# Optimization experiments

Measured on AMD Instinct MI355X. Metric: run time of the kernel, lower is better.

## Reference

```python
import math
import jax, jax.numpy as jnp
from jax import lax

D_MODEL = 4096
BATCH = 1
SEQ = 8192
DEPTH = 1
DEC_BATCH = 16
DEC_SEQ = 16

CHUNK = 64
D_MIX = D_MODEL
D_MLSTM = D_MIX // 2
D_S5 = D_MIX - D_MLSTM
M_HEADS = 4
M_DV = D_MLSTM // M_HEADS
M_DQK = M_DV // 2
CONV_W = 4
S5_GROUP = 16
S5_GROUPS = D_S5 // S5_GROUP
S5_STATE = 64
D_FF = ((8 * D_MODEL // 3 + 255) // 256) * 256
D_IN = 3 * D_MLSTM + D_S5 + 2 * M_HEADS
RMS_EPS = 1e-6


def rmsnorm(x, g):
    xf = x.astype(jnp.float32)
    y = xf * lax.rsqrt(jnp.mean(xf * xf, axis=-1, keepdims=True) + RMS_EPS)
    return (y * g.astype(jnp.float32)).astype(x.dtype)


def swiglu(x, w_gate, w_up, w_down):
    return (jax.nn.silu(x @ w_gate) * (x @ w_up)) @ w_down


def causal_conv(u, buf, w, b):
    L = u.shape[1]
    xp = jnp.concatenate([buf.astype(u.dtype), u], axis=1)
    y = b + xp[:, 0:L] * w[0]
    for j in range(1, CONV_W):
        y = y + xp[:, j:j + L] * w[j]
    return y, xp[:, L:]


def to_chunks(a, lc):
    bsz, nh, L = a.shape[:3]
    a = a.reshape((bsz, nh, L // lc, lc) + a.shape[3:])
    return jnp.moveaxis(a, 2, 0)


def from_chunks(a):
    a = jnp.moveaxis(a, 0, 2)
    return a.reshape((a.shape[0], a.shape[1], a.shape[2] * a.shape[3]) + a.shape[4:])


def mlstm_chunk(carry, inp):
    c0, n0, m0 = carry
    q, k, v, ig, lf = inp
    lc = q.shape[2]
    b = jnp.cumsum(lf, axis=-1)
    causal = jnp.tril(jnp.ones((lc, lc), dtype=bool))
    log_d = jnp.where(causal, b[..., :, None] - b[..., None, :] + ig[..., None, :], -jnp.inf)
    inter = b + m0[..., None]
    m_t = jnp.maximum(inter, jnp.max(log_d, axis=-1))
    s = jnp.einsum('bhtd,bhsd->bhts', q, k) * jnp.exp(log_d - m_t[..., None])
    w_inter = jnp.exp(inter - m_t)
    num = w_inter[..., None] * jnp.einsum('bhtd,bhde->bhte', q, c0) + jnp.einsum('bhts,bhse->bhte', s, v)
    den = w_inter * jnp.einsum('bhtd,bhd->bht', q, n0) + jnp.sum(s, axis=-1)
    h = num / jnp.maximum(jnp.abs(den), jnp.exp(-m_t))[..., None]
    b_last = b[..., -1]
    log_w = b_last[..., None] - b + ig
    m_new = jnp.maximum(b_last + m0, jnp.max(log_w, axis=-1))
    w = jnp.exp(log_w - m_new[..., None])
    decay = jnp.exp(b_last + m0 - m_new)
    c_new = decay[..., None, None] * c0 + jnp.einsum('bhs,bhsd,bhse->bhde', w, k, v)
    n_new = decay[..., None] * n0 + jnp.einsum('bhs,bhsd->bhd', w, k)
    return (c_new, n_new, m_new), h


def mlstm(q, k, v, ig, lf, c0, n0, m0):
    lc = min(CHUNK, q.shape[2])
    xs = (to_chunks(q, lc), to_chunks(k, lc), to_chunks(v, lc), to_chunks(ig, lc), to_chunks(lf, lc))
    (c, n, m), h = lax.scan(mlstm_chunk, (c0, n0, m0), xs)
    return from_chunks(h), c, n, m


def complex_combine(e1, e2):
    a1r, a1i, b1r, b1i = e1
    a2r, a2i, b2r, b2i = e2
    return (a1r * a2r - a1i * a2i,
            a1r * a2i + a1i * a2r,
            a2r * b1r - a2i * b1i + b2r,
            a2r * b1i + a2i * b1r + b2i)


def s5_discretize(a_re, a_im, log_dt, b_re, b_im):
    dt = jnp.exp(log_dt)[:, None]
    mag = jnp.exp(a_re * dt)
    ab_re = mag * jnp.cos(a_im * dt)
    ab_im = mag * jnp.sin(a_im * dt)
    den = a_re * a_re + a_im * a_im
    inv_re = a_re / den
    inv_im = -a_im / den
    f_re = ab_re - 1.0
    f_im = ab_im
    q_re = f_re * inv_re - f_im * inv_im
    q_im = f_re * inv_im + f_im * inv_re
    bb_re = q_re[..., None] * b_re - q_im[..., None] * b_im
    bb_im = q_re[..., None] * b_im + q_im[..., None] * b_re
    return ab_re, ab_im, bb_re, bb_im


def s5_scan(u, h_re, h_im, ab_re, ab_im, bb_re, bb_im, c_re, c_im, d):
    bsz, L = u.shape[:2]
    lc = min(CHUNK, L)
    uc = jnp.moveaxis(u.reshape(bsz, L // lc, lc, S5_GROUPS, S5_GROUP), 1, 0)

    def step(carry, u_c):
        hr, hi = carry
        bu_re = jnp.einsum('blgj,gpj->blgp', u_c, bb_re)
        bu_im = jnp.einsum('blgj,gpj->blgp', u_c, bb_im)
        bu_re = bu_re.at[:, 0].add(ab_re * hr - ab_im * hi)
        bu_im = bu_im.at[:, 0].add(ab_re * hi + ab_im * hr)
        a_r = jnp.broadcast_to(ab_re, bu_re.shape)
        a_i = jnp.broadcast_to(ab_im, bu_re.shape)
        _, _, sr, si = lax.associative_scan(complex_combine, (a_r, a_i, bu_re, bu_im), axis=1)
        y = (jnp.einsum('blgp,gjp->blgj', sr, c_re) - jnp.einsum('blgp,gjp->blgj', si, c_im)
             + d * u_c)
        return (sr[:, -1], si[:, -1]), y

    (hr, hi), y = lax.scan(step, (h_re, h_im), uc)
    y = jnp.moveaxis(y, 0, 1).reshape(bsz, L, D_S5)
    return y, hr, hi


def layer(x, m_c, m_n, m_m, conv_buf, s5_re, s5_im, p):
    dt = x.dtype
    bsz, L, _ = x.shape
    f32 = jnp.float32
    h = rmsnorm(x, p['ff1_norm_pre'])
    x = x + 0.5 * rmsnorm(swiglu(h, p['ff1_w_gate'], p['ff1_w_up'], p['ff1_w_down']), p['ff1_norm_post'])
    h = rmsnorm(x, p['mix_norm_pre'])
    proj = h @ p['w_in']
    u_m, v, o, u_s, ig, fg = jnp.split(
        proj, [D_MLSTM, 2 * D_MLSTM, 3 * D_MLSTM, 3 * D_MLSTM + D_S5, 3 * D_MLSTM + D_S5 + M_HEADS], axis=-1)
    cv, conv_new = causal_conv(u_m, conv_buf, p['mlstm_conv_w'], p['mlstm_conv_b'])
    cv = jax.nn.silu(cv).reshape(bsz, L, M_HEADS, M_DV)
    q = jnp.einsum('blhd,hde->bhle', cv, p['mlstm_w_q']).astype(f32)
    k = jnp.einsum('blhd,hde->bhle', cv, p['mlstm_w_k']).astype(f32) * (M_DQK ** -0.5)
    vh = v.reshape(bsz, L, M_HEADS, M_DV).transpose(0, 2, 1, 3).astype(f32)
    ig = (ig + p['mlstm_b_i']).astype(f32).transpose(0, 2, 1)
    lf = jax.nn.log_sigmoid((fg + p['mlstm_b_f']).astype(f32)).transpose(0, 2, 1)
    hm, c_new, n_new, m_new = mlstm(q, k, vh, ig, lf, m_c.astype(f32), m_n.astype(f32), m_m.astype(f32))
    hm = rmsnorm(hm, p['mlstm_head_norm'][:, None, :])
    hm = hm.transpose(0, 2, 1, 3).reshape(bsz, L, D_MLSTM).astype(dt) * jax.nn.sigmoid(o)
    ab_re, ab_im, bb_re, bb_im = s5_discretize(
        p['s5_a_re'].astype(f32), p['s5_a_im'].astype(f32), p['s5_log_dt'].astype(f32),
        p['s5_b_re'].astype(f32), p['s5_b_im'].astype(f32))
    ys, sr_new, si_new = s5_scan(
        u_s.astype(f32).reshape(bsz, L, S5_GROUPS, S5_GROUP), s5_re.astype(f32), s5_im.astype(f32),
        ab_re, ab_im, bb_re, bb_im, p['s5_c_re'].astype(f32), p['s5_c_im'].astype(f32), p['s5_d'].astype(f32))
    g = jax.nn.gelu(ys)
    ys = (g * jax.nn.sigmoid(g @ p['s5_w_glu'].astype(f32) + p['s5_b_glu'].astype(f32))).astype(dt)
    mix = jnp.concatenate([hm, ys], axis=-1) @ p['w_out']
    x = x + rmsnorm(mix, p['mix_norm_post'])
    h = rmsnorm(x, p['ff2_norm_pre'])
    x = x + 0.5 * rmsnorm(swiglu(h, p['ff2_w_gate'], p['ff2_w_up'], p['ff2_w_down']), p['ff2_norm_post'])
    return x, c_new, n_new, m_new, conv_new, sr_new, si_new


def setup_inputs(seed: int = 0) -> dict:
    key = jax.random.key(seed)
    ks = jax.random.split(key, 40)
    f32 = jnp.float32

    def nrm(k, shape, scale):
        return jax.random.normal(k, shape, f32) * scale

    def gain(k, shape):
        return 1.0 + 0.01 * jax.random.normal(k, shape, f32)

    b_f = jnp.linspace(3.0, 6.0, M_HEADS, dtype=f32)[None, :] + nrm(ks[20], (DEPTH, M_HEADS), 0.1)
    a_im = jnp.pi * jnp.arange(S5_STATE, dtype=f32)[None, None, :] + nrm(ks[23], (DEPTH, S5_GROUPS, S5_STATE), 0.01)
    return {
        'x_prompt': nrm(ks[0], (BATCH, SEQ, D_MODEL), 1.0),
        'x_sample': nrm(ks[1], (DEC_BATCH, DEC_SEQ, D_MODEL), 1.0),
        'state_mlstm_C': nrm(ks[2], (DEPTH, DEC_BATCH, M_HEADS, M_DQK, M_DV), M_DQK ** -0.5),
        'state_mlstm_n': nrm(ks[3], (DEPTH, DEC_BATCH, M_HEADS, M_DQK), 1.0),
        'state_mlstm_m': nrm(ks[4], (DEPTH, DEC_BATCH, M_HEADS), 1.0),
        'cache_mlstm_conv': nrm(ks[5], (DEPTH, DEC_BATCH, CONV_W - 1, D_MLSTM), 1.0),
        'state_s5_re': nrm(ks[6], (DEPTH, DEC_BATCH, S5_GROUPS, S5_STATE), 0.5),
        'state_s5_im': nrm(ks[7], (DEPTH, DEC_BATCH, S5_GROUPS, S5_STATE), 0.5),
        'ff1_norm_pre': gain(ks[8], (DEPTH, D_MODEL)),
        'ff1_norm_post': gain(ks[9], (DEPTH, D_MODEL)),
        'ff1_w_gate': nrm(ks[10], (DEPTH, D_MODEL, D_FF), D_MODEL ** -0.5),
        'ff1_w_up': nrm(ks[11], (DEPTH, D_MODEL, D_FF), D_MODEL ** -0.5),
        'ff1_w_down': nrm(ks[12], (DEPTH, D_FF, D_MODEL), D_FF ** -0.5),
        'mix_norm_pre': gain(ks[13], (DEPTH, D_MODEL)),
        'w_in': nrm(ks[14], (DEPTH, D_MODEL, D_IN), D_MODEL ** -0.5),
        'mlstm_conv_w': nrm(ks[15], (DEPTH, CONV_W, D_MLSTM), CONV_W ** -0.5),
        'mlstm_conv_b': nrm(ks[16], (DEPTH, D_MLSTM), 0.01),
        'mlstm_w_q': nrm(ks[17], (DEPTH, M_HEADS, M_DV, M_DQK), M_DV ** -0.5),
        'mlstm_w_k': nrm(ks[18], (DEPTH, M_HEADS, M_DV, M_DQK), M_DV ** -0.5),
        'mlstm_b_i': nrm(ks[19], (DEPTH, M_HEADS), 0.1),
        'mlstm_b_f': b_f,
        'mlstm_head_norm': gain(ks[21], (DEPTH, M_HEADS, M_DV)),
        's5_a_re': -0.5 + nrm(ks[22], (DEPTH, S5_GROUPS, S5_STATE), 0.01),
        's5_a_im': a_im,
        's5_log_dt': jax.random.uniform(ks[24], (DEPTH, S5_GROUPS), f32, math.log(1e-3), math.log(1e-1)),
        's5_b_re': nrm(ks[25], (DEPTH, S5_GROUPS, S5_STATE, S5_GROUP), (2 * S5_GROUP) ** -0.5),
        's5_b_im': nrm(ks[26], (DEPTH, S5_GROUPS, S5_STATE, S5_GROUP), (2 * S5_GROUP) ** -0.5),
        's5_c_re': nrm(ks[27], (DEPTH, S5_GROUPS, S5_GROUP, S5_STATE), (2 * S5_STATE) ** -0.5),
        's5_c_im': nrm(ks[28], (DEPTH, S5_GROUPS, S5_GROUP, S5_STATE), (2 * S5_STATE) ** -0.5),
        's5_d': nrm(ks[29], (DEPTH, S5_GROUPS, S5_GROUP), 1.0),
        's5_w_glu': nrm(ks[30], (DEPTH, D_S5, D_S5), D_S5 ** -0.5),
        's5_b_glu': nrm(ks[31], (DEPTH, D_S5), 0.01),
        'w_out': nrm(ks[32], (DEPTH, D_MIX, D_MODEL), D_MIX ** -0.5),
        'mix_norm_post': gain(ks[33], (DEPTH, D_MODEL)),
        'ff2_norm_pre': gain(ks[34], (DEPTH, D_MODEL)),
        'ff2_norm_post': gain(ks[35], (DEPTH, D_MODEL)),
# ... rest of the reference not shown
```

## Files before the change

kernel.hip:

```cpp
#include <hip/hip_runtime.h>
#include <cstdio>
#include <cstdint>
#include <type_traits>

#define MK_ONE_LAUNCH 1
#ifndef PROBE_MASK
#define PROBE_MASK 0
#endif

#define GAS __attribute__((address_space(1)))
#define LAS __attribute__((address_space(3)))
#define CAS __attribute__((address_space(4)))
typedef unsigned short bf16;
typedef short bf16x8 __attribute__((ext_vector_type(8)));
typedef short s16x4 __attribute__((ext_vector_type(4)));
typedef float f32x4 __attribute__((ext_vector_type(4)));
typedef float f32x2 __attribute__((ext_vector_type(2)));
typedef unsigned u32x4 __attribute__((ext_vector_type(4)));
typedef unsigned u32x2 __attribute__((ext_vector_type(2)));
typedef int i32x4 __attribute__((ext_vector_type(4)));

constexpr int D = 4096, TP = 8192, T = 8448, DFF = 11008, DM = 2048, NH = 4, DV = 512, DQK = 256;
constexpr int NG = 128, NP = 64, NJ = 16;
constexpr int NSU = 48;
// ... 522 lines not shown
        bf16* WT = (bf16*)c.WT;
#pragma unroll
        for (int j = 0; j < 8; ++j) { const int n = (lane >> 3) + 8 * j; const LAS float* s = scr + (8 * cl) * 65 + n;
            u32x4 o; o.x = cvt_pk_bf16(s[0 * 65] * scale, s[1 * 65] * scale); o.y = cvt_pk_bf16(s[2 * 65] * scale, s[3 * 65] * scale);
            o.z = cvt_pk_bf16(s[4 * 65] * scale, s[5 * 65] * scale); o.w = cvt_pk_bf16(s[6 * 65] * scale, s[7 * 65] * scale);
            *(u32x4*)(WT + (size_t)(c.drow0 + n) * c.ldk + c.k0 + 8 * cl) = o; }
    } else {
        { const int r8 = lane >> 3, c8 = lane & 7;
#pragma unroll
          for (int i = 0; i < 16; ++i) { LAS float* d = scr + (8 * i + r8) * 33 + 4 * c8; d[0] = v[i].x; d[1] = v[i].y; d[2] = v[i].z; d[3] = v[i].w; } }
        asm volatile("s_waitcnt lgkmcnt(0)" ::: "memory");
        signed char* WT8 = (signed char*)c.WT;
#pragma unroll
        for (int j = 0; j < 4; ++j) { const int n = (lane >> 3) + 8 * j; const LAS float* s = scr + (16 * cl) * 33 + n;
            u32x4 o; o.x = q8x4(s[0 * 33] * scale, s[1 * 33] * scale, s[2 * 33] * scale, s[3 * 33] * scale); o.y = q8x4(s[4 * 33] * scale, s[5 * 33] * scale, s[6 * 33] * scale, s[7 * 33] * scale);
            o.z = q8x4(s[8 * 33] * scale, s[9 * 33] * scale, s[10 * 33] * scale, s[11 * 33] * scale); o.w = q8x4(s[12 * 33] * scale, s[13 * 33] * scale, s[14 * 33] * scale, s[15 * 33] * scale);
            *(u32x4*)(WT8 + (size_t)(c.drow0 + n) * c.ldk + c.k0 + 16 * cl) = o; }
    }
    asm volatile("s_waitcnt lgkmcnt(0)" ::: "memory");
}
__device__ __forceinline__ float wscale(Frame& F, int t) { return ((volatile LAS float*)(F.lds + LDS_MISC))[64 + t]; }
__device__ __forceinline__ void p0_stats(Frame& F) {
    LAS float* red = (LAS float*)F.lds;
#pragma unroll
    for (int t = 2; t < 5; ++t) {
        const float* W = F.in[t == 2 ? I_F2G : t == 3 ? I_F2U : I_F2D]; float s = 0.f;
        for (int i = F.tid; i < DFF / 4; i += NTHREADS) {
            const f32x4 v = (t < 4) ? *(const f32x4*)(W + (size_t)2048 * DFF + 4 * i) : *(const f32x4*)(W + (size_t)(4000 + 1000 * (i / 1024)) * D + 4 * (i % 1024)); s += (v.x * v.x + v.y * v.y) + (v.z * v.z + v.w * v.w); }
        s = wave_sum(s);
        __syncthreads();
        if (F.lane == 0) red[F.wave] = s;
        __syncthreads();
        if (F.tid == 0) { const float tot = ((red[0] + red[1]) + (red[2] + red[3])) + ((red[4] + red[5]) + (red[6] + red[7]));
            ((volatile LAS float*)(F.lds + LDS_MISC))[64 + t] = 6.0f * sqrtf(tot * (1.0f / DFF)) * (1.0f / 127.0f); }
    }
    __syncthreads();
}
__device__ __forceinline__ void rms_row_to_i8(const float* xrow, const float* gain, signed char* qrow, float* sa, int lane) {
    const f32x4* xr = (const f32x4*)xrow + lane; const f32x4* gr = (const f32x4*)gain + lane;
    f32x4 v[16]; float s = 0.f;
#pragma unroll
    for (int j = 0; j < 16; ++j) { v[j] = xr[64 * j]; s += (v[j].x * v[j].x + v[j].y * v[j].y) + (v[j].z * v[j].z + v[j].w * v[j].w); }
    const float r = rsqrtf(wave_sum(s) * (1.f / D) + EPS); float am = 0.f;
#pragma unroll
    for (int j = 0; j < 16; ++j) { const f32x4 gg = gr[64 * j]; v[j] = v[j] * r * gg; am = fmaxf(fmaxf(am, fmaxf(fabsf(v[j].x), fabsf(v[j].y))), fmaxf(fabsf(v[j].z), fabsf(v[j].w))); }
    am = fmaxf(wave_max(am), 1e-20f); const float inv = 127.0f / am;
    unsigned* o4 = (unsigned*)qrow + lane;
#pragma unroll
    for (int j = 0; j < 16; ++j) o4[64 * j] = q8x4(v[j].x * inv, v[j].y * inv, v[j].z * inv, v[j].w * inv);
    if (lane == 0) *sa = am * (1.0f / 127.0f);
}
__device__ __forceinline__ void rms_row_to_bf16(const float* xrow, const float* gain, bf16* orow, int lane) {
    const f32x4* xr = (const f32x4*)xrow + lane; const f32x4* gr = (const f32x4*)gain + lane;
    f32x4 v[16]; float s = 0.f;
#pragma unroll
    for (int j = 0; j < 16; ++j) { v[j] = xr[64 * j]; s += (v[j].x * v[j].x + v[j].y * v[j].y) + (v[j].z * v[j].z + v[j].w * v[j].w); }
    const float r = rsqrtf(wave_sum(s) * (1.f / D) + EPS);
    u32x2* o8 = (u32x2*)orow + lane;
// ... 128 lines not shown
            const u32x2* db = (const u32x2*)((const bf16*)dbuf + (size_t)m * D) + F.lane;
#pragma unroll
            for (int j = 0; j < 16; ++j) { const u32x2 w = __builtin_nontemporal_load(db + 64 * j); v[j] = (f32x4){bflo(w.x), bfhi(w.x), bflo(w.y), bfhi(w.y)}; }
        } else {
#pragma unroll
            for (int j = 0; j < 16; ++j) v[j] = ((const LAS f32x4*)F.lds)[64 * j + F.lane];
            ROWPASS_LOAD_X();
        }
#undef ROWPASS_LOAD_X
        f32x4 gq[8];
#pragma unroll
        for (int j = 0; j < 8; ++j) gq[j] = gp[64 * j];
#pragma unroll
        for (int j = 0; j < 16; ++j) s += (v[j].x * v[j].x + v[j].y * v[j].y) + (v[j].z * v[j].z + v[j].w * v[j].w);
        const float r = rsqrtf(wave_sum(s) * (1.f / D) + EPS) * scale; float s2 = 0.f;
        f32x4* yo = (f32x4*)(F.out + O_Y + (size_t)m * D) + F.lane;
#pragma unroll
        for (int j = 0; j < 16; ++j) { f32x4 x;
            if (j == 8) {
#pragma unroll
                for (int jj = 0; jj < 8; ++jj) gq[jj] = gp[64 * (8 + jj)]; }
            if (MODE == 0) x = xf[j]; else { const u32x2 w = xw[j]; x = (f32x4){bflo(w.x), bfhi(w.x), bflo(w.y), bfhi(w.y)}; }
            const f32x4 gg = gq[j & 7]; v[j] = x + v[j] * r * gg;
            if (MODE == 2) __builtin_nontemporal_store(v[j], yo + 64 * j); else { u32x2 w; w.x = cvt_pk_bf16(v[j].x, v[j].y); w.y = cvt_pk_bf16(v[j].z, v[j].w); __builtin_nontemporal_store(w, xb + 64 * j); }
            s2 += (v[j].x * v[j].x + v[j].y * v[j].y) + (v[j].z * v[j].z + v[j].w * v[j].w); }
        if (MODE == 0) {
            const f32x4* gn = (const f32x4*)gnext + ln; u32x2* o8 = (u32x2*)(hout + (size_t)m * D) + F.lane;
#pragma unroll
            for (int j = 0; j < 8; ++j) gq[j] = gn[64 * j];
            const float r2 = rsqrtf(wave_sum(s2) * (1.f / D) + EPS);
#pragma unroll
            for (int j = 0; j < 16; ++j) {
                if (j == 8) {
#pragma unroll
                    for (int jj = 0; jj < 8; ++jj) gq[jj] = gn[64 * (8 + jj)]; }
                const f32x4 gg = gq[j & 7]; u32x2 w; w.x = cvt_pk_bf16(v[j].x * r2 * gg.x, v[j].y * r2 * gg.y); w.y = cvt_pk_bf16(v[j].z * r2 * gg.z, v[j].w * r2 * gg.w); o8[64 * j] = w; }
        }
        if (MODE == 1) {
            const f32x4* gn = (const f32x4*)gnext + ln; float am = 0.f;
            const float r2 = rsqrtf(wave_sum(s2) * (1.f / D) + EPS);
#pragma unroll
            for (int j = 0; j < 16; ++j) { const f32x4 gg = gn[64 * j]; v[j] = v[j] * r2 * gg; am = fmaxf(fmaxf(am, fmaxf(fabsf(v[j].x), fabsf(v[j].y))), fmaxf(fabsf(v[j].z), fabsf(v[j].w))); }
            am = fmaxf(wave_max(am), 1e-20f); const float inv = 127.0f / am;
            unsigned* o4 = (unsigned*)((signed char*)hout + (size_t)m * D) + F.lane;
#pragma unroll
            for (int j = 0; j < 16; ++j) o4[64 * j] = q8x4(v[j].x * inv, v[j].y * inv, v[j].z * inv, v[j].w * inv);
            WSP(float, WS_SA)[(size_t)m * 64 + F.lane] = am * (1.0f / 127.0f);
// ... 98 lines not shown
#pragma unroll 4
    for (int ks = 0; ks < 16; ++ks) {
        bf16x8 a[2], b[2];
#pragma unroll
        for (int i = 0; i < 2; ++i) a[i] = *(const bf16x8*)(A + (size_t)(16 * i) * 2048 + 32 * ks);
#pragma unroll
        for (int j = 0; j < 2; ++j) b[j] = *(const bf16x8*)(B + (size_t)(16 * j) * 512 + 32 * ks);
#pragma unroll
        for (int i = 0; i < 2; ++i)
#pragma unroll
            for (int j = 0; j < 2; ++j) acc[i][j] = __builtin_amdgcn_mfma_f32_16x16x32_bf16(a[i], b[j], acc[i][j], 0, 0, 0);
    }
    bf16* O = (isk ? WSP(bf16, WS_K) : WSP(bf16, WS_Q)) + (size_t)(TP + 32 * F.wave) * 1024 + h * 256 + cs * 32;
#pragma unroll
    for (int i = 0; i < 2; ++i)
#pragma unroll
        for (int j = 0; j < 2; ++j)
#pragma unroll
            for (int r = 0; r < 4; ++r) { const float own = acc[i][j][r], oth = __shfl_xor(own, 1);
                if (!(fr & 1)) *(unsigned*)(O + (size_t)(16 * i + 4 * fq + r) * 1024 + 16 * j + fr) = cvt_pk_bf16(own, oth); }
    }
}
__device__ __forceinline__ void p5_conv(Frame& F) {
    const int gt = F.vcu * NTHREADS + F.tid, NT = F.G * NTHREADS;
    const bf16* PB = WSP(bf16, WS_PB);
    {
        const int c8 = (gt & 255) * 8; bf16* CV = WSP(bf16, WS_CV);
        const float* cw = F.in[I_CONVW]; const float* cb = F.in[I_CONVB]; const float* cache = F.in[I_CONV];
        float w[4][8], bb[8];
#pragma unroll
        for (int j = 0; j < 4; ++j) { const f32x4 w0 = *(const f32x4*)(cw + j * 2048 + c8), w1 = *(const f32x4*)(cw + j * 2048 + c8 + 4);
            w[j][0] = w0.x; w[j][1] = w0.y; w[j][2] = w0.z; w[j][3] = w0.w; w[j][4] = w1.x; w[j][5] = w1.y; w[j][6] = w1.z; w[j][7] = w1.w; }
        { const f32x4 b0 = *(const f32x4*)(cb + c8), b1 = *(const f32x4*)(cb + c8 + 4); bb[0] = b0.x; bb[1] = b0.y; bb[2] = b0.z; bb[3] = b0.w; bb[4] = b1.x; bb[5] = b1.y; bb[6] = b1.z; bb[7] = b1.w; }
        for (int rb = gt >> 8; rb < T / 4; rb += NT >> 8) {
            const int row = 4 * rb; int pos, sb; if (row < TP) { pos = row; sb = -1; } else { pos = (row - TP) & 15; sb = (row - TP) >> 4; }
            u32x4 raw[7];
#pragma unroll
            for (int i = 0; i < 7; ++i) { const int rr = (pos - 3 + i >= 0) ? row - 3 + i : row; raw[i] = *(const u32x4*)(PB + (size_t)rr * 8192 + c8); }
            float u[7][8];
#pragma unroll
            for (int i = 0; i < 7; ++i) { const u32x4 q = raw[i]; u[i][0] = bflo(q.x); u[i][1] = bfhi(q.x); u[i][2] = bflo(q.y); u[i][3] = bfhi(q.y); u[i][4] = bflo(q.z); u[i][5] = bfhi(q.z); u[i][6] = bflo(q.w); u[i][7] = bfhi(q.w); }
            if (pos == 0) {
#pragma unroll
                for (int i = 0; i < 3; ++i) {
                    if (sb >= 0) { const float* cp = cache + ((size_t)sb * 3 + i) * 2048 + c8; const f32x4 a = *(const f32x4*)cp, b = *(const f32x4*)(cp + 4);
                        u[i][0] = a.x; u[i][1] = a.y; u[i][2] = a.z; u[i][3] = a.w; u[i][4] = b.x; u[i][5] = b.y; u[i][6] = b.z; u[i][7] = b.w; }
                    else {
#pragma unroll
                        for (int e = 0; e < 8; ++e) u[i][e] = 0.f; } } }
#pragma unroll
            for (int r = 0; r < 4; ++r) { float acc[8];
#pragma unroll
                for (int e = 0; e < 8; ++e) { float a = bb[e];
#pragma unroll
                    for (int j = 0; j < 4; ++j) a += u[r + j][e] * w[j][e];
                    acc[e] = siluf_(a); }
                u32x4 o; o.x = cvt_pk_bf16(acc[0], acc[1]); o.y = cvt_pk_bf16(acc[2], acc[3]); o.z = cvt_pk_bf16(acc[4], acc[5]); o.w = cvt_pk_bf16(acc[6], acc[7]);
                *(u32x4*)(CV + (size_t)(row + r) * 2048 + c8) = o; }
        }
    }
    for (int idx = gt; idx < 17 * 3 * 2048; idx += NT) {
        const int c = idx & 2047, r = (idx >> 11) % 3, sq = idx / (3 * 2048);
        const int row = (sq == 0) ? (TP - 3 + r) : (TP + (sq - 1) * 16 + 13 + r);
        const float v = bf2f(PB[(size_t)row * 8192 + c]);
        if (sq == 0) F.out[O_CONVP + (size_t)r * 2048 + c] = v; else F.out[O_CONVS + ((size_t)(sq - 1) * 3 + r) * 2048 + c] = v;
    }
}
__device__ __forceinline__ void p5_gates(Frame& F) {
    const int gw = F.vcu * NWAVES + F.wave, NGW = F.G * NWAVES;
    const float* GATES = WSP(float, WS_GATES);
    for (int task = gw; task < NSU * NH; task += NGW) {
        const int su = task >> 2, h = task & 3, row0 = su_row0(su), len = su_len(su);
        const float bi = F.in[I_BI][h], bfv = F.in[I_BF][h];
        float lf[4], ig[4];
#pragma unroll
        for (int i = 0; i < 4; ++i) { const int tl = 4 * F.lane + i;
            if (tl < len) { const float* gp = GATES + (size_t)(row0 + tl) * 8; ig[i] = gp[h] + bi; lf[i] = logsigmoidf_(gp[4 + h] + bfv); } else { ig[i] = -INFINITY; lf[i] = 0.f; } }
        float c[4]; c[0] = lf[0]; c[1] = c[0] + lf[1]; c[2] = c[1] + lf[2]; c[3] = c[2] + lf[3];
        float incl = c[3];
#pragma unroll
        for (int o = 1; o < 64; o <<= 1) { const float t = __shfl_up(incl, o); if (F.lane >= o) incl += t; }
        const float excl = incl - c[3];
        float b[4], a[4], mr[4];
#pragma unroll
        for (int i = 0; i < 4; ++i) { b[i] = excl + c[i]; a[i] = ig[i] - b[i]; }
        mr[0] = a[0]; mr[1] = fmaxf(mr[0], a[1]); mr[2] = fmaxf(mr[1], a[2]); mr[3] = fmaxf(mr[2], a[3]);
        float mincl = mr[3];
#pragma unroll
        for (int o = 1; o < 64; o <<= 1) { const float t = __shfl_up(mincl, o); if (F.lane >= o) mincl = fmaxf(mincl, t); }
        float mexcl = __shfl_up(mincl, 1); if (F.lane == 0) mexcl = -INFINITY;
#pragma unroll
        for (int i = 0; i < 4; ++i) { const int tl = 4 * F.lane + i;
// ... 88 lines not shown
    for (;;) {
        int task = 0; if (F.lane == 0) task = (int)__hip_atomic_fetch_add(ticket, 1u, __ATOMIC_RELAXED, __HIP_MEMORY_SCOPE_AGENT);
        task = __builtin_amdgcn_readfirstlane(task);
        if (task >= 31 * NG) break;
        const int su = task >> 7, g = task & 127, row0 = su * 256;
        S5C c; s5_setup(F, g, fr, fq, c);
        float hr[4] = {0.f, 0.f, 0.f, 0.f}, hi[4] = {0.f, 0.f, 0.f, 0.f};
        LAS unsigned char* ul = F.lds + F.wave * 16384;
        s5_stage_u(PB, row0, 256, g, ul, F.lane);
        for (int blk = 0; blk < 16; ++blk) s5_block<false>(c, s5_ufrag_lds(ul, blk, fr, fq), fr, fq, hr, hi, nullptr);
        asm volatile("s_waitcnt lgkmcnt(0)" ::: "memory"); __builtin_amdgcn_wave_barrier();
        if (fq == 0) {
#pragma unroll
            for (int nb = 0; nb < 4; ++nb) { const size_t o = (size_t)su * 8192 + g * 64 + 16 * nb + fr; WSP(float, WS_S5LOC)[o] = hr[nb]; WSP(float, WS_S5LOC)[(size_t)32 * 8192 + o] = hi[nb]; }
        }
    }
}
__device__ __forceinline__ void p7_s5_final(Frame& F) {
    const int gw = F.vcu * NWAVES + F.wave, NGW = F.G * NWAVES;
    LAS unsigned char* ul = F.lds + F.wave * 16384;
    LAS unsigned char* hs = ul + 8192;
    const bf16* PB = WSP(bf16, WS_PB); bf16* Gb = WSP(bf16, WS_G);
    const int fr = F.lane & 15, fq = F.lane >> 4;
    for (int task = gw; task < NSU * NG; task += NGW) {
        const int su = task >> 7, g = task & 127, row0 = su_row0(su), len = su_len(su);
        S5C c; s5_setup(F, g, fr, fq, c);
        float hr[4], hi[4];
        if (su < 32) {
            float pr[4], pi[4];
#pragma unroll
            for (int nb = 0; nb < 4; ++nb) { pr[nb] = c.a16r[nb]; pi[nb] = c.a16i[nb];
#pragma unroll
                for (int s = 0; s < 4; ++s) CMULADD(pr[nb], pi[nb], pr[nb], pi[nb], pr[nb], pi[nb], 0.f, 0.f);
                hr[nb] = 0.f; hi[nb] = 0.f; }
            for (int s0 = 0; s0 < su; s0 += 8) {
                float lr[4][8], li[4][8];
#pragma unroll
                for (int nb = 0; nb < 4; ++nb)
#pragma unroll
                    for (int k = 0; k < 8; ++k) { const int s = (s0 + k < su) ? s0 + k : su - 1; const size_t o = (size_t)s * 8192 + g * 64 + 16 * nb + fr; lr[nb][k] = WSP(float, WS_S5LOC)[o]; li[nb][k] = WSP(float, WS_S5LOC)[(size_t)32 * 8192 + o]; }
#pragma unroll
                for (int k = 0; k < 8; ++k) if (s0 + k < su) {
#pragma unroll
                    for (int nb = 0; nb < 4; ++nb) CMULADD(hr[nb], hi[nb], pr[nb], pi[nb], hr[nb], hi[nb], lr[nb][k], li[nb][k]); }
            }
        } else {
#pragma unroll
            for (int nb = 0; nb < 4; ++nb) { const int p = 16 * nb + fr; hr[nb] = F.in[I_S5RE][(size_t)(su - 32) * 8192 + g * 64 + p]; hi[nb] = F.in[I_S5IM][(size_t)(su - 32) * 8192 + g * 64 + p]; }
        }
        bf16x8 cf[4], dmf;
#pragma unroll
        for (int ks = 0; ks < 4; ++ks) {
            const size_t o = ((size_t)g * 16 + fr) * 64 + 16 * ks + 4 * fq; const f32x4 a = *(const f32x4*)(F.in[I_CRE] + o), b = *(const f32x4*)(F.in[I_CIM] + o);
            u32x4 w; w.x = cvt_pk_bf16(a.x, -b.x); w.y = cvt_pk_bf16(a.y, -b.y); w.z = cvt_pk_bf16(a.z, -b.z); w.w = cvt_pk_bf16(a.w, -b.w);
            cf[ks] = __builtin_bit_cast(bf16x8, w); }
        { const float dj = F.in[I_S5D][g * 16 + fr]; float e[8];
#pragma unroll
          for (int k = 0; k < 8; ++k) e[k] = (8 * fq + k == fr) ? dj : 0.f;
          u32x4 w; w.x = cvt_pk_bf16(e[0], e[1]); w.y = cvt_pk_bf16(e[2], e[3]); w.z = cvt_pk_bf16(e[4], e[5]); w.w = cvt_pk_bf16(e[6], e[7]); dmf = __builtin_bit_cast(bf16x8, w); }
        const int nblk = len >> 4;
        s5_stage_u(PB, row0, len, g, ul, F.lane);
        for (int blk = 0; blk < nblk; ++blk) {
            const bf16x8 uf = s5_ufrag_lds(ul, blk, fr, fq);
            s5_block<true>(c, uf, fr, fq, hr, hi, hs);
            asm volatile("s_waitcnt lgkmcnt(0)" ::: "memory"); __builtin_amdgcn_wave_barrier();
            f32x4 acc = __builtin_amdgcn_mfma_f32_16x16x32_bf16(uf, dmf, (f32x4){0.f, 0.f, 0.f, 0.f}, 0, 0, 0);
#pragma unroll
            for (int ks = 0; ks < 4; ++ks) { const bf16x8 af = *(const LAS bf16x8*)(hs + fr * 272 + (32 * ks + 8 * fq) * 2); acc = __builtin_amdgcn_mfma_f32_16x16x32_bf16(af, cf[ks], acc, 0, 0, 0); }
#pragma unroll
            for (int r = 0; r < 4; ++r) {
                const float own = gelu_tanh(acc[r]), oth = __shfl_xor(own, 1);
                if (!(fr & 1)) *(unsigned*)(Gb + (size_t)(row0 + 16 * blk + 4 * fq + r) * 2048 + g * 16 + fr) = cvt_pk_bf16(own, oth); }
            asm volatile("s_waitcnt lgkmcnt(0)" ::: "memory"); __builtin_amdgcn_wave_barrier();
        }
        if (fq == 0) {
#pragma unroll
            for (int nb = 0; nb < 4; ++nb) { const int p = 16 * nb + fr;
                if (su == 31) { F.out[O_S5REP + g * 64 + p] = hr[nb]; F.out[O_S5IMP + g * 64 + p] = hi[nb]; }
                if (su >= 32) { F.out[O_S5RES + (size_t)(su - 32) * 8192 + g * 64 + p] = hr[nb]; F.out[O_S5IMS + (size_t)(su - 32) * 8192 + g * 64 + p] = hi[nb]; } }
        }
    }
}

__device__ __forceinline__ bf16x8 tr_frag(const LAS unsigned char* p0, const LAS unsigned char* p1) {
    const s16x4 a = __builtin_amdgcn_ds_read_tr16_b64_v4i16((LAS s16x4*)p0), b = __builtin_amdgcn_ds_read_tr16_b64_v4i16((LAS s16x4*)p1);
    bf16x8 f; f[0] = a[0]; f[1] = a[1]; f[2] = a[2]; f[3] = a[3]; f[4] = b[0]; f[5] = b[1]; f[6] = b[2]; f[7] = b[3]; return f;
}
__device__ __forceinline__ void p7_m1(Frame& F) {
    constexpr int KP = 528, VP1 = 272;
    LAS unsigned char* KT = F.lds; LAS unsigned char* VT = F.lds + 64 * KP;
    const bf16* Kg = WSP(bf16, WS_K); const bf16* PB = WSP(bf16, WS_PB); const float* AARR = WSP(float, WS_AARR);
    int lane_l = F.lane; asm volatile("" : "+v"(lane_l));
    const int w = F.wave, wd = w >> 1, we = w & 1, fr = lane_l & 15, fq = lane_l >> 4;
    for (int unit = F.vcu; unit < 512; unit += F.G) {
        const int su = unit >> 4, h = (unit >> 2) & 3, es = unit & 3, row0 = su * 256;
        const float Asu = WSP(float, WS_SUA)[su * 4 + h];
        f32x4 acc[4][4];
#pragma unroll
        for (int i = 0; i < 4; ++i)
#pragma unroll
            for (int j = 0; j < 4; ++j) acc[i][j] = (f32x4){0.f, 0.f, 0.f, 0.f};
        float nk = 0.f;
        u32x4 pk[4], pv[2]; float pa[4];
#define M1_PREFETCH(KT_) do { const int s0_ = row0 + 64 * (KT_); int tq_ = F.tid; asm volatile("" : "+v"(tq_)); \
            _Pragma("unroll") for (int i = 0; i < 4; ++i) { const int c = tq_ + 512 * i, row = c >> 5, cc = c & 31; pa[i] = AARR[(size_t)h * T + s0_ + row]; pk[i] = *(const u32x4*)(Kg + (size_t)(s0_ + row) * 1024 + h * 256 + cc * 8); } \
            _Pragma("unroll") for (int i = 0; i < 2; ++i) { const int c = tq_ + 512 * i, row = c >> 4, cc = c & 15; pv[i] = *(const u32x4*)(PB + (size_t)(s0_ + row) * 8192 + 2048 + h * 512 + es * 128 + cc * 8); } } while (0)
        M1_PREFETCH(0);
        for (int kt = 0; kt < 4; ++kt) {
            { int tq = F.tid; asm volatile("" : "+v"(tq));
#pragma unroll
              for (int i = 0; i < 4; ++i) { const int c = tq + 512 * i, row = c >> 5, cc = c & 31;
                const float wgt = __expf(pa[i] - Asu); const u32x4 kv = pk[i];
                u32x4 o; o.x = cvt_pk_bf16(bflo(kv.x) * wgt, bfhi(kv.x) * wgt); o.y = cvt_pk_bf16(bflo(kv.y) * wgt, bfhi(kv.y) * wgt); o.z = cvt_pk_bf16(bflo(kv.z) * wgt, bfhi(kv.z) * wgt); o.w = cvt_pk_bf16(bflo(kv.w) * wgt, bfhi(kv.w) * wgt);
                *(LAS u32x4*)(KT + row * KP + cc * 16) = o; }
#pragma unroll
              for (int i = 0; i < 2; ++i) { const int c = tq + 512 * i, row = c >> 4, cc = c & 15; *(LAS u32x4*)(VT + row * VP1 + cc * 16) = pv[i]; } }
            if (kt + 1 < 4) M1_PREFETCH(kt + 1);
            __syncthreads();
// ... 229 lines not shown
                    for (int j = 0; j < 2; ++j) acc[j][et] = __builtin_amdgcn_mfma_f32_16x16x32_bf16(pf[j], vf, acc[j][et], 0, 0, 0); }
            }
        }
#undef M3_PREFETCH
#pragma unroll
        for (int j = 0; j < 2; ++j)
#pragma unroll
            for (int r = 0; r < 4; ++r) { const int tl = 16 * (2 * wt2 + j) + 4 * fq + r; const float inv = 1.0f / fmaxf(fabsf(s_den[tl]), s_em[tl]); float ss = 0.f;
#pragma unroll
                for (int et = 0; et < 8; ++et) { const float hv = acc[j][et][r] * inv; acc[j][et][r] = hv; ss += hv * hv; }
                ss += __shfl_xor(ss, 1); ss += __shfl_xor(ss, 2); ss += __shfl_xor(ss, 4); ss += __shfl_xor(ss, 8);
                if (fr == 0) s_rs[tl * 4 + we] = ss; }
        __syncthreads();
        const CAS float* hn = (const CAS float*)F.in[I_HN] + h * 512 + 128 * we + fr;
        float hnv[8];
#pragma unroll
        for (int et = 0; et < 8; ++et) hnv[et] = hn[16 * et];
#pragma unroll
        for (int j = 0; j < 2; ++j) {
            bf16 ogr[4][8];
#pragma unroll
            for (int r = 0; r < 4; ++r) { const int tl = 16 * (2 * wt2 + j) + 4 * fq + r; const size_t row = (size_t)(t0 + (tl < nvt ? tl : nvt - 1));
#pragma unroll
                for (int et = 0; et < 8; ++et) ogr[r][et] = __builtin_nontemporal_load(PB + row * 8192 + 4096 + h * 512 + 128 * we + 16 * et + fr); }
#pragma unroll
            for (int r = 0; r < 4; ++r) { const int tl = 16 * (2 * wt2 + j) + 4 * fq + r;
                const float rn = rsqrtf(((s_rs[tl * 4] + s_rs[tl * 4 + 1]) + (s_rs[tl * 4 + 2] + s_rs[tl * 4 + 3])) * (1.f / 512.f) + EPS); const size_t row = (size_t)(t0 + tl);
#pragma unroll
                for (int et = 0; et < 8; ++et) { const int e = 128 * we + 16 * et + fr;
                    const float own = acc[j][et][r] * rn * hnv[et] * sigmoidf_(bf2f(ogr[r][et])), oth = __shfl_xor(own, 1);
                    if (tl < nvt && !(fr & 1)) *(unsigned*)(MIX + row * 4096 + h * 512 + e) = cvt_pk_bf16(own, oth); } } }
        if (tid == 0) s_unit[0] = nextu;
    }
}

constexpr int N_PHASES = 16;
__global__ void __launch_bounds__(NTHREADS, 2) fwd_kernel(Args args) {
    extern __shared__ __attribute__((aligned(16))) unsigned char lds_raw[];
    Frame F;
    F.lds = (LAS unsigned char*)lds_raw;
    F.tid = threadIdx.x; F.lane = F.tid & 63; F.wave = __builtin_amdgcn_readfirstlane(F.tid >> 6);
    F.G = gridDim.x; { const int bx = blockIdx.x; F.vcu = (F.G % 8 == 0) ? (bx % 8) * (F.G / 8) + bx / 8 : bx; }
    F.in = args.in; F.out = args.out; F.ws = args.ws; F.pp = 0;
    volatile LAS unsigned* MISC = (volatile LAS unsigned*)(F.lds + LDS_MISC);
    if (F.tid < 32) MISC[F.tid] = 0u;
    __syncthreads();
    const int lo = args.ph_lo, hi = args.ph_hi;
// ... 7 lines not shown
#define PHASE(k, ...) if (IN(k)) { __VA_ARGS__ } SEAM(k); if constexpr (((PROBE_MASK) >> (k)) & 1) { F.pp = 1; if (IN(k)) { __VA_ARGS__ } SEAM(k); F.pp = 0; }
    PHASE(0, p0_stats(F); p0_prologue(F);)
    PHASE(1,
        if (F.G == 256 && bx >= 240) convert_static<1>(F, 240);
        else { const int GG = (F.G == 256) ? 240 : F.G;
        pg8::Gemm g{WSP(bf16, WS_HA), WSP(bf16, WS_W1GU), D, D, D, 0, 0}; pg8::StaticOrder S; S.init(T / 256, 2 * DFF / 256, 1, GG, bx);
        pg8::EpiSwiGLU E{WSP(bf16, WS_HID), DFF};
        pg8::gemm_phase<pg8::EpiSwiGLU, pg8::StaticOrder, true, true>(F.lds, g, S, E);
        if (F.G != 256) convert_static<1>(F, 0); })
    PHASE(2,
        pg8::Gemm g{WSP(bf16, WS_HID), WSP(bf16, WS_W1D), DFF, DFF, DFF, 0, 0}; pg8::StaticOrder S; S.init(32, D / 256, 1, F.G, bx);
        pg8::EpiBf16 E{WSP(bf16, WS_DBUF), D};
        pg8::gemm_phase<pg8::EpiBf16, pg8::StaticOrder, true, true>(F.lds, g, S, E);
        gemm_tail_splitk<172>(F, WSP(bf16, WS_HID), DFF, WSP(bf16, WS_W1D), DFF);)
    PHASE(3, row_pass<0>(F, WSP(float, WS_DBUF), F.in[I_F1POST], 0.5f, F.in[I_MIXPRE], WSP(bf16, WS_HA));)
    PHASE(4,
        if (F.G == 256 && bx >= 224) convert_static<2>(F, 224);
        else { const int GG = (F.G == 256) ? 224 : F.G;
        pg8::Gemm g{WSP(bf16, WS_HA), WSP(bf16, WS_WIN), D, D, D, 0, 0}; pg8::StaticOrder S; S.init(T / 256, 33, 1, GG, bx);
        pg8::EpiWin E{WSP(bf16, WS_PB), WSP(float, WS_GATES)};
        pg8::gemm_phase<pg8::EpiWin, pg8::StaticOrder, true, true>(F.lds, g, S, E);
        if (F.G != 256) convert_static<2>(F, 0); })
    PHASE(5, p5_conv(F); p5_gates(F); p5_s5_local(F);)
    PHASE(6,
        pg8::Gemm g{WSP(bf16, WS_CV), WSP(bf16, WS_WQK), 2048, 512, 512, 512, (size_t)512 * 512}; pg8::StaticOrder S; S.init(32, 2, 4, F.G, bx);
        pg8::EpiQK E{WSP(bf16, WS_Q), WSP(bf16, WS_K)};
        pg8::gemm_phase<pg8::EpiQK, pg8::StaticOrder, true, true>(F.lds, g, S, E);)
    PHASE(7, p7_m1(F); p7_sample_qk(F); p7_s5_final(F);)
    PHASE(8,
        p8_m2(F); p8_m4(F);
        pg8::Gemm g{WSP(bf16, WS_G), WSP(bf16, WS_WGLU), 2048, 2048, 2048, 0, 0}; pg8::StaticOrder S; S.init(32, 8, 1, F.G, bx);
        pg8::EpiGLU E{WSP(bf16, WS_G), F.in[I_BGLU], WSP(bf16, WS_HA)};
        pg8::gemm_phase<pg8::EpiGLU, pg8::StaticOrder, true, true>(F.lds, g, S, E);
        if (F.vcu >= 64 && F.vcu < 128) {
            const int c = F.vcu - 64, pn = c & 7, ch = c >> 3;
            pg8::Gemm gt{WSP(bf16, WS_G) + (size_t)TP * 2048 + (size_t)ch * 256, WSP(bf16, WS_WGLU) + (size_t)ch * 256, 2048, 2048, 256, 0, 0};
            pg8::OneUnit S1{pn}; pg8::EpiF32 E1{WSP(float, WS_SLAB) + (size_t)ch * 256 * 2048, 2048};
            pg8::gemm_phase<pg8::EpiF32, pg8::OneUnit, true, true>(F.lds, gt, S1, E1); })
    PHASE(9, glu_tail_fixup(F); p9_m3(F);)
    PHASE(10,
        pg8::Gemm g{WSP(bf16, WS_HA), WSP(bf16, WS_WOUT), D, D, D, 0, 0}; pg8::StaticOrder S; S.init(32, D / 256, 1, F.G, bx);
        pg8::EpiBf16 E{WSP(bf16, WS_DBUF), D};
        pg8::gemm_phase<pg8::EpiBf16, pg8::StaticOrder, true, true>(F.lds, g, S, E);
        gemm_tail_splitk<64>(F, WSP(bf16, WS_HA), D, WSP(bf16, WS_WOUT), D);)
    if (IN(11)) { row_pass<1>(F, WSP(float, WS_DBUF), F.in[I_MIXPOST], 1.0f, F.in[I_F2PRE], WSP(bf16, WS_HQ)); } SEAM(11);
    PHASE(12,
        if (F.G == 256 && bx >= 240) convert_static<3>(F, 240);
        else { const int GG = (F.G == 256) ? 240 : F.G;
        pg8::Gemm g{WSP(bf16, WS_HQ), WSP(bf16, WS_W2GU), D / 2, D / 2, D / 2, 0, 0}; pg8::StaticOrder S; S.init(T / 256, 2 * DFF / 256, 1, GG, bx);
        pg8::EpiSwiGLU8 E{WSP(bf16, WS_HID), DFF, WSP(float, WS_SA), wscale(F, 2), wscale(F, 3)};
        pg8::gemm_phase<pg8::EpiSwiGLU8, pg8::StaticOrder, true, true, false, true>(F.lds, g, S, E);
        if (F.G != 256) convert_static<3>(F, 0); })
    PHASE(13, p13_quant(F);)
    PHASE(14,
        pg8::Gemm g{WSP(bf16, WS_HID8), WSP(bf16, WS_W2D), DFF / 2, DFF / 2, DFF / 2, 0, 0}; pg8::StaticOrder S; S.init(32, D / 256, 1, F.G, bx);
        pg8::EpiBf16S E{WSP(bf16, WS_DBUF), D, WSP(float, WS_SA2), wscale(F, 4)};
        pg8::gemm_phase<pg8::EpiBf16S, pg8::StaticOrder, true, true, false, true>(F.lds, g, S, E);
        gemm_tail_splitk<86, true>(F, WSP(bf16, WS_HID8), DFF / 2, WSP(bf16, WS_W2D), DFF / 2, WSP(float, WS_SA2), wscale(F, 4));)
    if (IN(15)) { row_pass<2>(F, WSP(float, WS_DBUF), F.in[I_F2POST], 0.5f, nullptr, nullptr); }
#undef PHASE
#undef IN
#undef SEAM
}

extern "C" void kernel_launch(void* const* d_in, const int* in_sizes, int n_in, void* d_out, int out_size, void* d_ws, size_t ws_size, hipStream_t stream) {
    static int grid = 0;
    if (grid == 0) {
        if (n_in != N_IN || out_size != (int)O_END || ws_size < WS_END) { fprintf(stderr, "kernel_launch: unexpected shapes (n_in %d, out %d, ws %zu, need %zu)\n", n_in, out_size, ws_size, (size_t)WS_END); grid = -1; return; }
        int dev = 0, cus = 0;
        if (hipGetDevice(&dev) != hipSuccess || hipDeviceGetAttribute(&cus, hipDeviceAttributeMultiprocessorCount, dev) != hipSuccess) { grid = -1; return; }
        if (hipFuncSetAttribute((const void*)fwd_kernel, hipFuncAttributeMaxDynamicSharedMemorySize, LDS_BYTES) != hipSuccess) { fprintf(stderr, "kernel_launch: hipFuncSetAttribute failed\n"); grid = -1; return; }
        int per_cu = 0; (void)hipOccupancyMaxActiveBlocksPerMultiprocessor(&per_cu, (const void*)fwd_kernel, NTHREADS, LDS_BYTES); (void)hipGetLastError();
        grid = cus;
    }
    if (grid < 0) return;
    (void)hipMemsetAsync((char*)d_ws + WS_CTL, 0, CTL_BYTES, stream);
    Args a{};
    for (int i = 0; i < N_IN; ++i) a.in[i] = (const float*)d_in[i];
    a.out = (float*)d_out; a.ws = (unsigned char*)d_ws;
#if MK_ONE_LAUNCH
    a.ph_lo = 0; a.ph_hi = N_PHASES;
    hipLaunchKernelGGL(fwd_kernel, dim3(grid), dim3(NTHREADS), LDS_BYTES, stream, a);
#else
    for (int p = 0; p < N_PHASES; ++p) { a.ph_lo = p; a.ph_hi = p + 1; hipLaunchKernelGGL(fwd_kernel, dim3(grid), dim3(NTHREADS), LDS_BYTES, stream, a); }
#endif
}
```

Measured before the change: 4.351 ms.

## Replace phase barriers with fine-grained flags and merge weight-stat reductions

Phase 6 now publishes per-tile completion flags so the phase 7 mLSTM work can start on a tile once its q/k data is ready, instead of waiting at a grid-wide barrier. Phases 8 and 9 are merged, with atomic counters guarding the m3 step and the GLU tail fixup. Several smaller changes come along: the three weight-norm reductions are fused into one pass, S5 group setup is hoisted out of the task loop when the group index stays fixed, conv and gates run on only half the waves, and some nontemporal loads and stores become regular ones. The ordering rests on spin-waits and release/acquire fences, and the control-area memset grows, which adds risk of deadlock or ordering bugs.

```diff
diff --git a/kernel.hip b/kernel.hip
--- a/kernel.hip
+++ b/kernel.hip
@@ -568,18 +568,17 @@
 __device__ __forceinline__ float wscale(Frame& F, int t) { return ((volatile LAS float*)(F.lds + LDS_MISC))[64 + t]; }
 __device__ __forceinline__ void p0_stats(Frame& F) {
     LAS float* red = (LAS float*)F.lds;
-#pragma unroll
-    for (int t = 2; t < 5; ++t) {
-        const float* W = F.in[t == 2 ? I_F2G : t == 3 ? I_F2U : I_F2D]; float s = 0.f;
-        for (int i = F.tid; i < DFF / 4; i += NTHREADS) {
-            const f32x4 v = (t < 4) ? *(const f32x4*)(W + (size_t)2048 * DFF + 4 * i) : *(const f32x4*)(W + (size_t)(4000 + 1000 * (i / 1024)) * D + 4 * (i % 1024)); s += (v.x * v.x + v.y * v.y) + (v.z * v.z + v.w * v.w); }
-        s = wave_sum(s);
-        __syncthreads();
-        if (F.lane == 0) red[F.wave] = s;
-        __syncthreads();
-        if (F.tid == 0) { const float tot = ((red[0] + red[1]) + (red[2] + red[3])) + ((red[4] + red[5]) + (red[6] + red[7]));
-            ((volatile LAS float*)(F.lds + LDS_MISC))[64 + t] = 6.0f * sqrtf(tot * (1.0f / DFF)) * (1.0f / 127.0f); }
-    }
+    float s[3] = {0.f, 0.f, 0.f};
+    for (int i = F.tid; i < DFF / 4; i += NTHREADS) {
+        const f32x4 v0 = *(const f32x4*)(F.in[I_F2G] + (size_t)2048 * DFF + 4 * i), v1 = *(const f32x4*)(F.in[I_F2U] + (size_t)2048 * DFF + 4 * i), v2 = *(const f32x4*)(F.in[I_F2D] + (size_t)(4000 + 1000 * (i / 1024)) * D + 4 * (i % 1024));
+        s[0] += (v0.x * v0.x + v0.y * v0.y) + (v0.z * v0.z + v0.w * v0.w); s[1] += (v1.x * v1.x + v1.y * v1.y) + (v1.z * v1.z + v1.w * v1.w); s[2] += (v2.x * v2.x + v2.y * v2.y) + (v2.z * v2.z + v2.w * v2.w); }
+#pragma unroll
+    for (int t = 0; t < 3; ++t) s[t] = wave_sum(s[t]);
+    __syncthreads();
+    if (F.lane == 0) { red[F.wave] = s[0]; red[8 + F.wave] = s[1]; red[16 + F.wave] = s[2]; }
+    __syncthreads();
+    if (F.tid < 3) { const LAS float* r = red + 8 * F.tid; const float tot = ((r[0] + r[1]) + (r[2] + r[3])) + ((r[4] + r[5]) + (r[6] + r[7]));
+        ((volatile LAS float*)(F.lds + LDS_MISC))[66 + F.tid] = 6.0f * sqrtf(tot * (1.0f / DFF)) * (1.0f / 127.0f); }
     __syncthreads();
 }
 __device__ __forceinline__ void rms_row_to_i8(const float* xrow, const float* gain, signed char* qrow, float* sa, int lane) {
@@ -754,7 +753,7 @@
                 for (int jj = 0; jj < 8; ++jj) gq[jj] = gp[64 * (8 + jj)]; }
             if (MODE == 0) x = xf[j]; else { const u32x2 w = xw[j]; x = (f32x4){bflo(w.x), bfhi(w.x), bflo(w.y), bfhi(w.y)}; }
             const f32x4 gg = gq[j & 7]; v[j] = x + v[j] * r * gg;
-            if (MODE == 2) __builtin_nontemporal_store(v[j], yo + 64 * j); else { u32x2 w; w.x = cvt_pk_bf16(v[j].x, v[j].y); w.y = cvt_pk_bf16(v[j].z, v[j].w); __builtin_nontemporal_store(w, xb + 64 * j); }
+            if (MODE == 2) __builtin_nontemporal_store(v[j], yo + 64 * j); else { u32x2 w; w.x = cvt_pk_bf16(v[j].x, v[j].y); w.y = cvt_pk_bf16(v[j].z, v[j].w); xb[64 * j] = w; }
             s2 += (v[j].x * v[j].x + v[j].y * v[j].y) + (v[j].z * v[j].z + v[j].w * v[j].w); }
         if (MODE == 0) {
             const f32x4* gn = (const f32x4*)gnext + ln; u32x2* o8 = (u32x2*)(hout + (size_t)m * D) + F.lane;
@@ -899,7 +898,8 @@
     }
 }
 __device__ __forceinline__ void p5_conv(Frame& F) {
-    const int gt = F.vcu * NTHREADS + F.tid, NT = F.G * NTHREADS;
+    if (F.wave < 4) return;
+    const int gt = F.vcu * 256 + (F.tid - 256), NT = F.G * 256;
     const bf16* PB = WSP(bf16, WS_PB);
     {
         const int c8 = (gt & 255) * 8; bf16* CV = WSP(bf16, WS_CV);
@@ -944,7 +944,8 @@
     }
 }
 __device__ __forceinline__ void p5_gates(Frame& F) {
-    const int gw = F.vcu * NWAVES + F.wave, NGW = F.G * NWAVES;
+    if (F.wave < 4) return;
+    const int gw = F.vcu * 4 + (F.wave - 4), NGW = F.G * 4;
     const float* GATES = WSP(float, WS_GATES);
     for (int task = gw; task < NSU * NH; task += NGW) {
         const int su = task >> 2, h = task & 3, row0 = su_row0(su), len = su_len(su);
@@ -1079,33 +1080,9 @@
     LAS unsigned char* hs = ul + 8192;
     const bf16* PB = WSP(bf16, WS_PB); bf16* Gb = WSP(bf16, WS_G);
     const int fr = F.lane & 15, fq = F.lane >> 4;
-    for (int task = gw; task < NSU * NG; task += NGW) {
-        const int su = task >> 7, g = task & 127, row0 = su_row0(su), len = su_len(su);
-        S5C c; s5_setup(F, g, fr, fq, c);
-        float hr[4], hi[4];
-        if (su < 32) {
-            float pr[4], pi[4];
-#pragma unroll
-            for (int nb = 0; nb < 4; ++nb) { pr[nb] = c.a16r[nb]; pi[nb] = c.a16i[nb];
-#pragma unroll
-                for (int s = 0; s < 4; ++s) CMULADD(pr[nb], pi[nb], pr[nb], pi[nb], pr[nb], pi[nb], 0.f, 0.f);
-                hr[nb] = 0.f; hi[nb] = 0.f; }
-            for (int s0 = 0; s0 < su; s0 += 8) {
-                float lr[4][8], li[4][8];
-#pragma unroll
-                for (int nb = 0; nb < 4; ++nb)
-#pragma unroll
-                    for (int k = 0; k < 8; ++k) { const int s = (s0 + k < su) ? s0 + k : su - 1; const size_t o = (size_t)s * 8192 + g * 64 + 16 * nb + fr; lr[nb][k] = WSP(float, WS_S5LOC)[o]; li[nb][k] = WSP(float, WS_S5LOC)[(size_t)32 * 8192 + o]; }
-#pragma unroll
-                for (int k = 0; k < 8; ++k) if (s0 + k < su) {
-#pragma unroll
-                    for (int nb = 0; nb < 4; ++nb) CMULADD(hr[nb], hi[nb], pr[nb], pi[nb], hr[nb], hi[nb], lr[nb][k], li[nb][k]); }
-            }
-        } else {
-#pragma unroll
-            for (int nb = 0; nb < 4; ++nb) { const int p = 16 * nb + fr; hr[nb] = F.in[I_S5RE][(size_t)(su - 32) * 8192 + g * 64 + p]; hi[nb] = F.in[I_S5IM][(size_t)(su - 32) * 8192 + g * 64 + p]; }
-        }
-        bf16x8 cf[4], dmf;
+    S5C c; bf16x8 cf[4], dmf;
+    auto group_setup = [&](const int g) __attribute__((always_inline)) {
+        s5_setup(F, g, fr, fq, c);
 #pragma unroll
         for (int ks = 0; ks < 4; ++ks) {
             const size_t o = ((size_t)g * 16 + fr) * 64 + 16 * ks + 4 * fq; const f32x4 a = *(const f32x4*)(F.in[I_CRE] + o), b = *(const f32x4*)(F.in[I_CIM] + o);
@@ -1115,6 +1092,35 @@
 #pragma unroll
           for (int k = 0; k < 8; ++k) e[k] = (8 * fq + k == fr) ? dj : 0.f;
           u32x4 w; w.x = cvt_pk_bf16(e[0], e[1]); w.y = cvt_pk_bf16(e[2], e[3]); w.z = cvt_pk_bf16(e[4], e[5]); w.w = cvt_pk_bf16(e[6], e[7]); dmf = __builtin_bit_cast(bf16x8, w); }
+    };
+    const bool same_g = (NGW & (NG - 1)) == 0;
+    if (same_g) group_setup(gw & (NG - 1));
+    for (int task = gw; task < NSU * NG; task += NGW) {
+        const int su = task >> 7, g = task & 127, row0 = su_row0(su), len = su_len(su);
+        if (!same_g) group_setup(g);
+        float hr[4], hi[4];
+        if (su < 32) {
+            float pr[4], pi[4];
+#pragma unroll
+            for (int nb = 0; nb < 4; ++nb) { pr[nb] = c.a16r[nb]; pi[nb] = c.a16i[nb];
+#pragma unroll
+                for (int s = 0; s < 4; ++s) CMULADD(pr[nb], pi[nb], pr[nb], pi[nb], pr[nb], pi[nb], 0.f, 0.f);
+                hr[nb] = 0.f; hi[nb] = 0.f; }
+            for (int s0 = 0; s0 < su; s0 += 8) {
+                float lr[4][8], li[4][8];
+#pragma unroll
+                for (int nb = 0; nb < 4; ++nb)
+#pragma unroll
+                    for (int k = 0; k < 8; ++k) { const int s = (s0 + k < su) ? s0 + k : su - 1; const size_t o = (size_t)s * 8192 + g * 64 + 16 * nb + fr; lr[nb][k] = WSP(float, WS_S5LOC)[o]; li[nb][k] = WSP(float, WS_S5LOC)[(size_t)32 * 8192 + o]; }
+#pragma unroll
+                for (int k = 0; k < 8; ++k) if (s0 + k < su) {
+#pragma unroll
+                    for (int nb = 0; nb < 4; ++nb) CMULADD(hr[nb], hi[nb], pr[nb], pi[nb], hr[nb], hi[nb], lr[nb][k], li[nb][k]); }
+            }
+        } else {
+#pragma unroll
+            for (int nb = 0; nb < 4; ++nb) { const int p = 16 * nb + fr; hr[nb] = F.in[I_S5RE][(size_t)(su - 32) * 8192 + g * 64 + p]; hi[nb] = F.in[I_S5IM][(size_t)(su - 32) * 8192 + g * 64 + p]; }
+        }
         const int nblk = len >> 4;
         s5_stage_u(PB, row0, len, g, ul, F.lane);
         for (int blk = 0; blk < nblk; ++blk) {
@@ -1151,6 +1157,13 @@
     const int w = F.wave, wd = w >> 1, we = w & 1, fr = lane_l & 15, fq = lane_l >> 4;
     for (int unit = F.vcu; unit < 512; unit += F.G) {
         const int su = unit >> 4, h = (unit >> 2) & 3, es = unit & 3, row0 = su * 256;
+        if (F.tid == 0) {
+            const unsigned* fl = (const unsigned*)(F.ws + WS_CTL) + 32768 + 64 * ((su * 4 + h) * 2 + 1);
+            for (unsigned sp = 0; sp < (1u << 20); ++sp) { if (__hip_atomic_load(fl, __ATOMIC_RELAXED, __HIP_MEMORY_SCOPE_AGENT) != 0u) break; __builtin_amdgcn_s_sleep(2); }
+            __builtin_amdgcn_fence(__ATOMIC_ACQUIRE, "agent");
+            asm volatile("s_waitcnt vmcnt(0)" ::: "memory");
+        }
+        __syncthreads();
         const float Asu = WSP(float, WS_SUA)[su * 4 + h];
         f32x4 acc[4][4];
 #pragma unroll
@@ -1426,7 +1439,7 @@
 #pragma unroll
             for (int r = 0; r < 4; ++r) { const int tl = 16 * (2 * wt2 + j) + 4 * fq + r; const size_t row = (size_t)(t0 + (tl < nvt ? tl : nvt - 1));
 #pragma unroll
-                for (int et = 0; et < 8; ++et) ogr[r][et] = __builtin_nontemporal_load(PB + row * 8192 + 4096 + h * 512 + 128 * we + 16 * et + fr); }
+                for (int et = 0; et < 8; ++et) ogr[r][et] = PB[row * 8192 + 4096 + h * 512 + 128 * we + 16 * et + fr]; }
 #pragma unroll
             for (int r = 0; r < 4; ++r) { const int tl = 16 * (2 * wt2 + j) + 4 * fq + r;
                 const float rn = rsqrtf(((s_rs[tl * 4] + s_rs[tl * 4 + 1]) + (s_rs[tl * 4 + 2] + s_rs[tl * 4 + 3])) * (1.f / 512.f) + EPS); const size_t row = (size_t)(t0 + tl);
@@ -1480,13 +1493,30 @@
         pg8::gemm_phase<pg8::EpiWin, pg8::StaticOrder, true, true>(F.lds, g, S, E);
         if (F.G != 256) convert_static<2>(F, 0); })
     PHASE(5, p5_conv(F); p5_gates(F); p5_s5_local(F);)
-    PHASE(6,
+    if (IN(6)) {
         pg8::Gemm g{WSP(bf16, WS_CV), WSP(bf16, WS_WQK), 2048, 512, 512, 512, (size_t)512 * 512}; pg8::StaticOrder S; S.init(32, 2, 4, F.G, bx);
         pg8::EpiQK E{WSP(bf16, WS_Q), WSP(bf16, WS_K)};
-        pg8::gemm_phase<pg8::EpiQK, pg8::StaticOrder, true, true>(F.lds, g, S, E);)
-    PHASE(7, p7_m1(F); p7_sample_qk(F); p7_s5_final(F);)
+        pg8::gemm_phase<pg8::EpiQK, pg8::StaticOrder, true, true>(F.lds, g, S, E);
+        __syncthreads();
+        if (F.tid == 0) {
+            __builtin_amdgcn_fence(__ATOMIC_RELEASE, "agent");
+            asm volatile("s_waitcnt vmcnt(0)" ::: "memory");
+            unsigned* fl = (unsigned*)(F.ws + WS_CTL) + 32768;
+            for (int i = 0; i < 2; ++i) {
+                const long L = (long)i * F.G + bx; if (L >= 256) break;
+                const int z = (int)(L / 64); int wgid = (int)(L % 64); { const int q = 8, xcd = wgid % 8, off = wgid / 8; wgid = xcd * q + off; }
+                const int nig = 16, gid = wgid / nig, fm = gid * 8, pm = fm + (wgid % nig) % 8, pn = (wgid % nig) / 8;
+                __hip_atomic_store(fl + 64 * ((pm * 4 + z) * 2 + pn), 1u, __ATOMIC_RELAXED, __HIP_MEMORY_SCOPE_AGENT); }
+        }
+    }
+    if (!(IN(6) && IN(7))) {   }
+    PHASE(7, p7_s5_final(F); p7_sample_qk(F); p7_m1(F);)
     PHASE(8,
-        p8_m2(F); p8_m4(F);
+        unsigned* hand = (unsigned*)(F.ws + WS_CTL) + 49152;
+        p8_m2(F);
+        asm volatile("s_waitcnt vmcnt(0)" ::: "memory"); __syncthreads();
+        if (F.tid == 0) { __builtin_amdgcn_fence(__ATOMIC_RELEASE, "agent"); asm volatile("s_waitcnt vmcnt(0)" ::: "memory"); (void)__hip_atomic_fetch_add(hand, 1u, __ATOMIC_RELAXED, __HIP_MEMORY_SCOPE_AGENT); }
+        p8_m4(F);
         pg8::Gemm g{WSP(bf16, WS_G), WSP(bf16, WS_WGLU), 2048, 2048, 2048, 0, 0}; pg8::StaticOrder S; S.init(32, 8, 1, F.G, bx);
         pg8::EpiGLU E{WSP(bf16, WS_G), F.in[I_BGLU], WSP(bf16, WS_HA)};
         pg8::gemm_phase<pg8::EpiGLU, pg8::StaticOrder, true, true>(F.lds, g, S, E);
@@ -1494,8 +1524,18 @@
             const int c = F.vcu - 64, pn = c & 7, ch = c >> 3;
             pg8::Gemm gt{WSP(bf16, WS_G) + (size_t)TP * 2048 + (size_t)ch * 256, WSP(bf16, WS_WGLU) + (size_t)ch * 256, 2048, 2048, 256, 0, 0};
             pg8::OneUnit S1{pn}; pg8::EpiF32 E1{WSP(float, WS_SLAB) + (size_t)ch * 256 * 2048, 2048};
-            pg8::gemm_phase<pg8::EpiF32, pg8::OneUnit, true, true>(F.lds, gt, S1, E1); })
-    PHASE(9, glu_tail_fixup(F); p9_m3(F);)
+            pg8::gemm_phase<pg8::EpiF32, pg8::OneUnit, true, true>(F.lds, gt, S1, E1);
+            __syncthreads();
+            if (F.tid == 0) { __builtin_amdgcn_fence(__ATOMIC_RELEASE, "agent"); asm volatile("s_waitcnt vmcnt(0)" ::: "memory"); (void)__hip_atomic_fetch_add(hand + 64, 1u, __ATOMIC_RELAXED, __HIP_MEMORY_SCOPE_AGENT); } }
+        if (F.tid == 0) { for (unsigned sp = 0; sp < (1u << 20); ++sp) { if (__hip_atomic_load(hand, __ATOMIC_RELAXED, __HIP_MEMORY_SCOPE_AGENT) >= (unsigned)F.G) break; __builtin_amdgcn_s_sleep(2); }
+            __builtin_amdgcn_fence(__ATOMIC_ACQUIRE, "agent"); asm volatile("s_waitcnt vmcnt(0)" ::: "memory"); }
+        __syncthreads();
+        p9_m3(F);
+        if (F.tid == 0) { const unsigned want = F.G >= 128 ? 64u : (F.G > 64 ? (unsigned)(F.G - 64) : 0u);
+            for (unsigned sp = 0; sp < (1u << 20); ++sp) { if (__hip_atomic_load(hand + 64, __ATOMIC_RELAXED, __HIP_MEMORY_SCOPE_AGENT) >= want) break; __builtin_amdgcn_s_sleep(2); }
+            __builtin_amdgcn_fence(__ATOMIC_ACQUIRE, "agent"); asm volatile("s_waitcnt vmcnt(0)" ::: "memory"); }
+        __syncthreads();
+        glu_tail_fixup(F);)
     PHASE(10,
         pg8::Gemm g{WSP(bf16, WS_HA), WSP(bf16, WS_WOUT), D, D, D, 0, 0}; pg8::StaticOrder S; S.init(32, D / 256, 1, F.G, bx);
         pg8::EpiBf16 E{WSP(bf16, WS_DBUF), D};
@@ -1532,7 +1572,7 @@
         grid = cus;
     }
     if (grid < 0) return;
-    (void)hipMemsetAsync((char*)d_ws + WS_CTL, 0, CTL_BYTES, stream);
+    (void)hipMemsetAsync((char*)d_ws + WS_CTL, 0, 200 * 1024, stream);
     Args a{};
     for (int i = 0; i < N_IN; ++i) a.in[i] = (const float*)d_in[i];
     a.out = (float*)d_out; a.ws = (unsigned char*)d_ws;
```

Measured after the change: 4.305 ms, median of 2. Within noise of the previous version (-1.1%).
